# Optimization experiments

Measured on AMD Instinct MI355X. Metric: run time of the kernel, lower is better.

The kernel has to match this reference:

```python
"""Hybrid decoder trunk: DEPTH layers, each with parallel head groups (Hymba-style).

Each layer: RMSNorm -> one combined input projection whose columns are split into
  group A: 16-head LongNet-style dilated sliding-window attention, (window, dilation)
           branches (128,1), (512,4), (2048,16), keys gathered by stride, branches
           merged per position by their softmax denominators;
  group B: 16-query / 2-kv-head sliding-window (128) grouped-query attention with
           learned per-head attention sinks, computed in banded 128-blocks;
both with causal ALiBi penalties; per-group output RMSNorm, concatenation, one output
projection, residual add; then RMSNorm -> SwiGLU FFN -> residual add. Final RMSNorm.

Inputs: x (BATCH, SEQ, D_MODEL) float32 plus stacked per-layer weights.
Output: (BATCH, SEQ, D_MODEL).
"""
import jax, jax.numpy as jnp
from jax import lax

D_MODEL = 2048
BATCH = 4
SEQ = 2048
DEPTH = 4

HEAD_DIM = 64
N_HEADS_A = 16
N_HEADS_B = 16
N_KV_B = 2
REP_B = N_HEADS_B // N_KV_B
D_A = N_HEADS_A * HEAD_DIM
D_B = N_HEADS_B * HEAD_DIM
D_KV_B = N_KV_B * HEAD_DIM
D_MIX = D_A + D_B
IN_COLS = 3 * D_A + D_B + 2 * D_KV_B
N_ALIBI = N_HEADS_A + N_HEADS_B
DILATED_CFG = ((128, 1), (512, 4), (2048, 16))
SWA_WINDOW = 128
BLK = 128
D_FF = -(-(8 * D_MODEL) // (3 * 256)) * 256
EPS = 1e-6


def rmsnorm(x, g):
    xf = x.astype(jnp.float32)
    y = xf * lax.rsqrt(jnp.mean(xf * xf, axis=-1, keepdims=True) + EPS)
    return (y * g.astype(jnp.float32)).astype(x.dtype)


def alibi_slopes():
    idx = jnp.arange(N_ALIBI, dtype=jnp.float32)
    s = jnp.exp2(-8.0 * (idx + 1.0) / N_ALIBI)
    return s[0::2], s[1::2]


def banded_parts(q, k, v, slopes, max_dist, pos_scale):
    """Causal banded attention over a (sub)sequence, keys at sub-distance 0..max_dist.
    q: (N, G, R, L, Dh); k, v: (N, G, L, Dh); slopes: (G, R).
    Returns unnormalised numerator (N,G,R,L,Dh), row max and denominator (N,G,R,L,1)."""
    n, g, r, L, dh = q.shape
    nb = -(-L // BLK)
    pad = nb * BLK - L
    q = jnp.pad(q, ((0, 0), (0, 0), (0, 0), (0, pad), (0, 0)))
    k = jnp.pad(k, ((0, 0), (0, 0), (BLK, pad), (0, 0)))
    v = jnp.pad(v, ((0, 0), (0, 0), (BLK, pad), (0, 0)))
    qb = q.reshape(n, g, r, nb, BLK, dh)
    kb = k.reshape(n, g, nb + 1, BLK, dh)
    vb = v.reshape(n, g, nb + 1, BLK, dh)
    kw = jnp.concatenate([kb[:, :, :-1], kb[:, :, 1:]], axis=3)
    vw = jnp.concatenate([vb[:, :, :-1], vb[:, :, 1:]], axis=3)
    scores = jnp.einsum('ngrbqd,ngbkd->ngrbqk', qb, kw).astype(jnp.float32) * (dh ** -0.5)
    qi = jnp.arange(BLK)[:, None]
    ki = jnp.arange(2 * BLK)[None, :]
    dist = qi + BLK - ki
    key_pos = jnp.arange(nb)[:, None, None] * BLK + ki[None] - BLK
    valid = (dist >= 0) & (dist <= max_dist) & (key_pos >= 0)
    bias = -slopes.astype(jnp.float32)[:, :, None, None, None] * (dist * pos_scale).astype(jnp.float32)
    logits = jnp.where(valid, scores + bias, -jnp.inf)
    m = jnp.max(logits, axis=-1, keepdims=True)
    p = jnp.exp(logits - m)
    s = jnp.sum(p, axis=-1, keepdims=True)
    num = jnp.einsum('ngrbqk,ngbkd->ngrbqd', p, vw.astype(jnp.float32))
    num = num.reshape(n, g, r, nb * BLK, dh)[:, :, :, :L]
    m = m.reshape(n, g, r, nb * BLK, 1)[:, :, :, :L]
    s = s.reshape(n, g, r, nb * BLK, 1)[:, :, :, :L]
    return num, m, s


def dilated_attention(q, k, v, slopes):
    """q, k, v: (B, H, S, Dh); slopes: (H,). Returns (B, H, S, Dh) float32."""
    b, h, s_len, dh = q.shape
    nums, ms, ss = [], [], []
    for window, d in DILATED_CFG:
        ls = s_len // d

        def to_sub(t):
            return t.reshape(b, h, ls, d, dh).transpose(3, 0, 1, 2, 4).reshape(d * b, h, ls, dh)

        def from_sub(t):
            c = t.shape[-1]
            return t[:, :, 0].reshape(d, b, h, ls, c).transpose(1, 2, 3, 0, 4).reshape(b, h, s_len, c)

        num, m, sm = banded_parts(to_sub(q)[:, :, None], to_sub(k), to_sub(v),
                                  slopes[:, None], window // d, d)
        nums.append(from_sub(num))
        ms.append(from_sub(m))
        ss.append(from_sub(sm))
    m_all = jnp.maximum(jnp.maximum(ms[0], ms[1]), ms[2])
    w = [jnp.exp(mi - m_all) for mi in ms]
    numer = nums[0] * w[0] + nums[1] * w[1] + nums[2] * w[2]
    denom = ss[0] * w[0] + ss[1] * w[1] + ss[2] * w[2]
    return numer / denom


def swa_sink_attention(q, k, v, slopes, sinks):
    """q: (B, KV, R, S, Dh); k, v: (B, KV, S, Dh); slopes, sinks: (KV, R)."""
    num, m, s = banded_parts(q, k, v, slopes, SWA_WINDOW - 1, 1)
    sink = sinks.astype(jnp.float32)[None, :, :, None, None]
    m2 = jnp.maximum(m, sink)
    c = jnp.exp(m - m2)
    return (num * c) / (s * c + jnp.exp(sink - m2))


def setup_inputs(seed: int = 0) -> dict:
    key = jax.random.key(seed)
    ks = jax.random.split(key, 12)
    f32 = jnp.float32
    x = jax.random.normal(ks[0], (BATCH, SEQ, D_MODEL), f32)
    attn_norm = 1.0 + 0.05 * jax.random.normal(ks[1], (DEPTH, D_MODEL), f32)
    w_in = jax.random.normal(ks[2], (DEPTH, D_MODEL, IN_COLS), f32) * D_MODEL ** -0.5
    sinks = 0.5 * jax.random.normal(ks[3], (DEPTH, N_HEADS_B), f32)
    out_norm_a = 1.0 + 0.05 * jax.random.normal(ks[4], (DEPTH, D_A), f32)
    out_norm_b = 1.0 + 0.05 * jax.random.normal(ks[5], (DEPTH, D_B), f32)
    w_out = jax.random.normal(ks[6], (DEPTH, D_MIX, D_MODEL), f32) * D_MIX ** -0.5
    ffn_norm = 1.0 + 0.05 * jax.random.normal(ks[7], (DEPTH, D_MODEL), f32)
    w_gate = jax.random.normal(ks[8], (DEPTH, D_MODEL, D_FF), f32) * D_MODEL ** -0.5
    w_up = jax.random.normal(ks[9], (DEPTH, D_MODEL, D_FF), f32) * D_MODEL ** -0.5
    w_down = jax.random.normal(ks[10], (DEPTH, D_FF, D_MODEL), f32) * D_FF ** -0.5
    final_norm = 1.0 + 0.05 * jax.random.normal(ks[11], (D_MODEL,), f32)
    return {"x": x, "attn_norm": attn_norm, "w_in": w_in, "sinks": sinks,
            "out_norm_a": out_norm_a, "out_norm_b": out_norm_b, "w_out": w_out,
            "ffn_norm": ffn_norm, "w_gate": w_gate, "w_up": w_up, "w_down": w_down,
            "final_norm": final_norm}


def reference(x, attn_norm, w_in, sinks, out_norm_a, out_norm_b, w_out,
              ffn_norm, w_gate, w_up, w_down, final_norm):
    b, s_len, _ = x.shape
    slopes_a, slopes_b = alibi_slopes()
    slopes_b = slopes_b.reshape(N_KV_B, REP_B)
    for l in range(DEPTH):
        h = rmsnorm(x, attn_norm[l])
        proj = jnp.einsum('bsd,de->bse', h, w_in[l])
        c0, c1, c2 = D_A, 2 * D_A, 3 * D_A
        c3, c4 = c2 + D_B, c2 + D_B + D_KV_B
        qa = proj[..., :c0].reshape(b, s_len, N_HEADS_A, HEAD_DIM).transpose(0, 2, 1, 3)
        ka = proj[..., c0:c1].reshape(b, s_len, N_HEADS_A, HEAD_DIM).transpose(0, 2, 1, 3)
        va = proj[..., c1:c2].reshape(b, s_len, N_HEADS_A, HEAD_DIM).transpose(0, 2, 1, 3)
        qb = proj[..., c2:c3].reshape(b, s_len, N_KV_B, REP_B, HEAD_DIM).transpose(0, 2, 3, 1, 4)
        kb = proj[..., c3:c4].reshape(b, s_len, N_KV_B, HEAD_DIM).transpose(0, 2, 1, 3)
        vb = proj[..., c4:].reshape(b, s_len, N_KV_B, HEAD_DIM).transpose(0, 2, 1, 3)

        out_a = dilated_attention(qa, ka, va, slopes_a)
        out_a = out_a.transpose(0, 2, 1, 3).reshape(b, s_len, D_A).astype(x.dtype)
        out_b = swa_sink_attention(qb, kb, vb, slopes_b, sinks[l].reshape(N_KV_B, REP_B))
        out_b = out_b.transpose(0, 3, 1, 2, 4).reshape(b, s_len, D_B).astype(x.dtype)
        mix = jnp.concatenate([rmsnorm(out_a, out_norm_a[l]),
                               rmsnorm(out_b, out_norm_b[l])], axis=-1)
        x = x + jnp.einsum('bse,ed->bsd', mix, w_out[l])
        h = rmsnorm(x, ffn_norm[l])
        gate = jnp.einsum('bsd,df->bsf', h, w_gate[l])
        up = jnp.einsum('bsd,df->bsf', h, w_up[l])
        x = x + jnp.einsum('bsf,fd->bsd', jax.nn.silu(gate) * up, w_down[l])
    return rmsnorm(x, final_norm)
```

## Files before the change

kernel.hip:

```cpp
#include <hip/hip_runtime.h>
#include <hip/hip_cooperative_groups.h>
#include <cstdio>
#include <cstdint>
namespace cg = cooperative_groups;
namespace pg8 {
#define PG8_LAS __attribute__((address_space(3)))
typedef unsigned short bf16_t;
typedef short bf16x8 __attribute__((ext_vector_type(8)));
typedef float f32x4 __attribute__((ext_vector_type(4)));
typedef unsigned u32x4 __attribute__((ext_vector_type(4)));
constexpr int BM = 256, BK = 64, HALF = 128, HTB = HALF * BK * 2  , STAGE_BYTES = 8 * HTB, NXCD = 8, WGM = 8;

__host__ __device__ __forceinline__ int lds_byte(int r, int c) { const int st = (r >> 4) * 2 + (c >> 5), rr = r & 15, cc = c & 31, ob = rr * 64 + cc * 2; return st * 1024 + (ob ^ (((ob >> 9) & 1) << 5)); }
__host__ __device__ __forceinline__ void stage_rc(int b, int& R, int& C) { const int st = b / 1024, sb = b % 1024, swz = sb ^ (((sb >> 9) & 1) << 5); R = (st >> 1) * 16 + swz / 64; C = (st & 1) * 32 + (swz % 64) / 2; }
__host__ __device__ __forceinline__ int perm32(int rho) { const int n = rho >> 4, i = rho & 15; return 8 * (i >> 2) + 4 * n + (i & 3); }

struct Unit { int pm, pn; };
struct Gemm { const bf16_t* A; const bf16_t* Bt; int M, N, K; };

struct StaticOrder {
    int nM, nN, nwg, G, c;
    __host__ __device__ void init(int M, int N, int G_, int c_) { nM = M / BM; nN = N / BM; nwg = nM * nN; G = G_; c = c_; }
    __host__ __device__ bool next(int i, Unit& u) const {
        const long L = (long)i * G + c; if (L >= nwg) return false;
        int wgid = (int)L; { const int q = nwg / NXCD, r = nwg % NXCD, xcd = wgid % NXCD, off = wgid / NXCD; wgid = (xcd < r ? xcd * (q + 1) : r * (q + 1) + (xcd - r) * q) + off; }
        const int nig = WGM * nN, gid = wgid / nig, fm = gid * WGM, gsz = (nM - fm) < WGM ? (nM - fm) : WGM;
        u.pm = fm + ((wgid % nig) % gsz); u.pn = (wgid % nig) / gsz; return true;
    }
    __device__ __forceinline__ void a_ready(const Unit&) const {}
    __device__ __forceinline__ void done(const Unit&) const {}
};

__device__ __forceinline__ unsigned cvt_pk_bf16(float lo, float hi) { unsigned r; asm volatile("v_cvt_pk_bf16_f32 %0, %1, %2" : "=v"(r) : "v"(lo), "v"(hi)); return r; }
typedef float f32x2 __attribute__((ext_vector_type(2)));
template <class Epi, class Sched, bool ALIGN_EPI = false, bool SP2 = false>
__device__ __forceinline__ void gemm_phase(PG8_LAS unsigned char* lds, const Gemm g, const Sched& S, const Epi& E) {
    int tid_l = threadIdx.x; asm volatile("" : "+v"(tid_l));
    const int tid = tid_l, wid = __builtin_amdgcn_readfirstlane(tid >> 6), lane = tid & 63, wr = wid >> 2, wc = wid & 3, fr = lane & 15, fq = lane >> 4;
    const int K = g.K, nt = K / BK;
    unsigned voffA[2], voffB[2];
#pragma unroll
    for (int i = 0; i < 2; ++i) { int R, C; stage_rc(tid * 16 + i * 8192, R, C); const int Rb = Epi::PERM ? ((R & ~31) + perm32(R & 31)) : R;
        voffA[i] = (unsigned)(R * K + C) * 2u; voffB[i] = (unsigned)(Rb * K + C) * 2u; }
    const size_t kstep = (size_t)(BK * 2);
    const size_t hstep = (size_t)HALF * K * 2;
    const size_t tstep = 2 * hstep;
    const unsigned ldsw = (unsigned)wid * 1024u;
    const int aoff = lds_byte(wr * 64 + fr, fq * 8), boff = lds_byte(wc * 32 + fr, fq * 8);
#define PG8_SA(b, h) (((b) * 2 + (h)) * HTB)
#define PG8_SB(b, h) ((4 + (b) * 2 + (h)) * HTB)
#define PG8_STAGE(bufoff, gbase, voff) do { _Pragma("unroll") for (int _i = 0; _i < 2; ++_i) \
        __builtin_amdgcn_global_load_lds((const unsigned*)((const char*)(gbase) + (voff)[_i]), (PG8_LAS unsigned*)(lds + (bufoff) + ldsw + _i * 8192), 16, 0, 0); } while (0)
#define PG8_LDA(dst, b, h) do { _Pragma("unroll") for (int m = 0; m < 4; ++m) _Pragma("unroll") for (int k = 0; k < 2; ++k) dst[m][k] = *(const PG8_LAS bf16x8*)(lds + PG8_SA(b, h) + aoff + m * 2048 + k * 1024); } while (0)
#define PG8_LDB(dst, b, h) do { _Pragma("unroll") for (int n = 0; n < 2; ++n) _Pragma("unroll") for (int k = 0; k < 2; ++k) dst[n][k] = *(const PG8_LAS bf16x8*)(lds + PG8_SB(b, h) + boff + n * 2048 + k * 1024); } while (0)
#define PG8_MMA(ai, bj, At, Bt) do { __builtin_amdgcn_s_setprio(1); _Pragma("unroll") for (int m = 0; m < 4; ++m) _Pragma("unroll") for (int n = 0; n < 2; ++n) _Pragma("unroll") for (int k = 0; k < 2; ++k) \
        acc[ai][bj][m][n] = __builtin_amdgcn_mfma_f32_16x16x32_bf16(Bt[n][k], At[m][k], acc[ai][bj][m][n], 0, 0, 0); __builtin_amdgcn_s_setprio(0); } while (0)
#define PG8_WAIT_V(n) asm volatile("s_waitcnt vmcnt(" #n ")" ::: "memory")
#define PG8_WAIT_L(n) asm volatile("s_waitcnt lgkmcnt(" #n ")" ::: "memory")
#define PG8_BAR __builtin_amdgcn_s_barrier()
#define PG8_SCHED __builtin_amdgcn_sched_barrier(0)
    Unit cur, nxt; int ui = 0;
    if (!S.next(0, cur)) return;
    f32x4 acc[2][2][4][2];
#pragma unroll
    for (int a = 0; a < 2; ++a)
#pragma unroll
        for (int b = 0; b < 2; ++b)
#pragma unroll
            for (int m = 0; m < 4; ++m)
#pragma unroll
                for (int n = 0; n < 2; ++n) acc[a][b][m][n] = (f32x4){0.f, 0.f, 0.f, 0.f};
    bf16x8 At[4][2], B0[2][2], B1[2][2];
    const char* cA = (const char*)g.A + (size_t)cur.pm * tstep; const char* cB = (const char*)g.Bt + (size_t)cur.pn * tstep;
    S.a_ready(cur);
    if constexpr (SP2) {
        PG8_STAGE(PG8_SB(0, 0), cB, voffB); PG8_STAGE(PG8_SB(0, 1), cB + hstep, voffB); PG8_STAGE(PG8_SA(0, 0), cA, voffA); PG8_STAGE(PG8_SA(0, 1), cA + hstep, voffA);
        if (wr == 1) PG8_BAR;
        PG8_WAIT_V(2); PG8_BAR;
        PG8_STAGE(PG8_SB(1, 0), cB + kstep, voffB); PG8_STAGE(PG8_SA(1, 0), cA + kstep, voffA); PG8_STAGE(PG8_SB(1, 1), cB + hstep + kstep, voffB);
        PG8_WAIT_V(6); PG8_BAR;
    } else {
        PG8_STAGE(PG8_SB(0, 0), cB, voffB); PG8_STAGE(PG8_SA(0, 0), cA, voffA); PG8_STAGE(PG8_SB(0, 1), cB + hstep, voffB); PG8_STAGE(PG8_SA(0, 1), cA + hstep, voffA);
        if (wr == 1) PG8_BAR;
        PG8_WAIT_V(4); PG8_BAR;
        PG8_STAGE(PG8_SB(1, 0), cB + kstep, voffB); PG8_STAGE(PG8_SA(1, 0), cA + kstep, voffA); PG8_STAGE(PG8_SB(1, 1), cB + hstep + kstep, voffB);
        PG8_WAIT_V(6); PG8_BAR;
    }
    for (;;) {
        const bool has_next = S.next(ui + 1, nxt);
        const char* nA = has_next ? (const char*)g.A + (size_t)nxt.pm * tstep : cA; const char* nB = has_next ? (const char*)g.Bt + (size_t)nxt.pn * tstep : cB;
        for (int t = 0; t < nt; t += 2) {
            const bool last = (t == nt - 2);
            const char* a1 = cA + (size_t)(t + 1) * kstep;
            const char* a2 = last ? nA : cA + (size_t)(t + 2) * kstep; const char* b2 = last ? nB : cB + (size_t)(t + 2) * kstep;
            const char* a3 = a2 + kstep; const char* b3 = b2 + kstep;
            if (last && has_next) S.a_ready(nxt);
            if constexpr (SP2) {
            PG8_LDB(B0, 0, 0); PG8_LDB(B1, 0, 1); PG8_SCHED; PG8_LDA(At, 0, 0); PG8_STAGE(PG8_SA(1, 1), a1 + hstep, voffA);
            PG8_WAIT_V(8); PG8_WAIT_L(0); PG8_BAR; PG8_MMA(0, 0, At, B0); PG8_MMA(0, 1, At, B1); PG8_BAR; PG8_SCHED;
            PG8_LDA(At, 0, 1); PG8_STAGE(PG8_SB(0, 0), b2, voffB); PG8_STAGE(PG8_SB(0, 1), b2 + hstep, voffB); PG8_STAGE(PG8_SA(0, 0), a2, voffA);
            PG8_WAIT_V(8); PG8_WAIT_L(0); PG8_BAR; PG8_MMA(1, 0, At, B0); PG8_MMA(1, 1, At, B1); PG8_BAR; PG8_SCHED;
            PG8_LDB(B0, 1, 0); PG8_LDB(B1, 1, 1); PG8_SCHED; PG8_LDA(At, 1, 0); PG8_STAGE(PG8_SA(0, 1), a2 + hstep, voffA);
            PG8_WAIT_V(8); PG8_WAIT_L(0); PG8_BAR; PG8_MMA(0, 0, At, B0); PG8_MMA(0, 1, At, B1); PG8_BAR; PG8_SCHED;
            PG8_LDA(At, 1, 1); PG8_STAGE(PG8_SB(1, 0), b3, voffB); PG8_STAGE(PG8_SB(1, 1), b3 + hstep, voffB); PG8_STAGE(PG8_SA(1, 0), a3, voffA);
            PG8_WAIT_V(8); PG8_WAIT_L(0); PG8_BAR; PG8_MMA(1, 0, At, B0); PG8_MMA(1, 1, At, B1); PG8_BAR; PG8_SCHED;
            } else {
            PG8_LDB(B0, 0, 0); PG8_SCHED; PG8_LDA(At, 0, 0); PG8_STAGE(PG8_SA(1, 1), a1 + hstep, voffA);
            PG8_WAIT_L(8); PG8_BAR; PG8_WAIT_L(0); PG8_MMA(0, 0, At, B0); PG8_BAR; PG8_SCHED;
            PG8_LDB(B1, 0, 1); PG8_STAGE(PG8_SB(0, 0), b2, voffB);
            PG8_BAR; PG8_WAIT_L(0); PG8_MMA(0, 1, At, B1); PG8_BAR;
            PG8_LDA(At, 0, 1); PG8_STAGE(PG8_SA(0, 0), a2, voffA);
            PG8_BAR; PG8_WAIT_L(0); PG8_MMA(1, 0, At, B0); PG8_BAR; PG8_SCHED;
            PG8_STAGE(PG8_SB(0, 1), b2 + hstep, voffB);
            PG8_WAIT_V(6); PG8_BAR; PG8_MMA(1, 1, At, B1); PG8_BAR;
            PG8_LDB(B0, 1, 0); PG8_SCHED; PG8_LDA(At, 1, 0); PG8_STAGE(PG8_SA(0, 1), a2 + hstep, voffA);
            PG8_WAIT_L(8); PG8_BAR; PG8_WAIT_L(0); PG8_MMA(0, 0, At, B0); PG8_BAR; PG8_SCHED;
            PG8_LDB(B1, 1, 1); PG8_STAGE(PG8_SB(1, 0), b3, voffB);
            PG8_BAR; PG8_WAIT_L(0); PG8_MMA(0, 1, At, B1); PG8_BAR;
            PG8_LDA(At, 1, 1); PG8_STAGE(PG8_SA(1, 0), a3, voffA);
            PG8_BAR; PG8_WAIT_L(0); PG8_MMA(1, 0, At, B0); PG8_BAR; PG8_SCHED;
            PG8_STAGE(PG8_SB(1, 1), b3 + hstep, voffB);
            PG8_WAIT_V(6); PG8_BAR; PG8_MMA(1, 1, At, B1); PG8_BAR;
            }
        }
        if constexpr (ALIGN_EPI) { if (wr == 0) PG8_BAR; }
        if constexpr (!Epi::AFTER_DRAIN) { E(acc, cur, wr, wc, fr, fq); S.done(cur); }
        if (!has_next) break;
#pragma unroll
        for (int a = 0; a < 2; ++a)
#pragma unroll
            for (int b = 0; b < 2; ++b)
#pragma unroll
                for (int m = 0; m < 4; ++m)
#pragma unroll
                    for (int n = 0; n < 2; ++n) acc[a][b][m][n] = (f32x4){0.f, 0.f, 0.f, 0.f};
        cur = nxt; cA = nA; cB = nB; ++ui;
        if constexpr (ALIGN_EPI) { if (wr == 1) PG8_BAR; }
    }
    PG8_WAIT_V(0);
    if constexpr (!ALIGN_EPI) { if (wr == 0) PG8_BAR; }
    PG8_BAR;
    if constexpr (Epi::AFTER_DRAIN) { E.fused(acc, cur, wr, wc, fr, fq, lds, wid, lane); S.done(cur); }
#undef PG8_SA
#undef PG8_SB
#undef PG8_STAGE
#undef PG8_LDA
#undef PG8_LDB
#undef PG8_MMA
#undef PG8_WAIT_V
#undef PG8_WAIT_L
#undef PG8_BAR
#undef PG8_SCHED
}
}

#define LAS __attribute__((address_space(3)))
typedef unsigned short bf16;
typedef unsigned v4u __attribute__((ext_vector_type(4)));
typedef unsigned v2u __attribute__((ext_vector_type(2)));
typedef float f32x4 __attribute__((ext_vector_type(4)));
typedef short bf16x8 __attribute__((ext_vector_type(8)));
typedef short v4i16_t __attribute__((ext_vector_type(4)));

constexpr int BATCH = 4, SEQ = 2048, DM = 2048, DEPTH = 4;
constexpr int T = BATCH * SEQ;
constexpr int IN_COLS = 4352, DFF = 5632, NGU = 2 * DFF;
constexpr int C_QA = 0, C_KA = 1024, C_VA = 2048, C_QB = 3072, C_KB = 4096, C_VB = 4224;
constexpr float EPS = 1e-6f, LOG2E = 1.4426950408889634f;
constexpr int NWAVES = 8, NTHREADS = 512;
constexpr int LDS_BYTES = 136 * 1024;

constexpr size_t SZ_WIN = (size_t)IN_COLS * DM * 2, SZ_WOUT = (size_t)DM * DM * 2, SZ_WGU = (size_t)NGU * DM * 2, SZ_WDN = (size_t)DM * DFF * 2;
constexpr size_t WS_WIN = 0;
constexpr size_t WS_WOUT = WS_WIN + DEPTH * SZ_WIN;
constexpr size_t WS_WGU = WS_WOUT + DEPTH * SZ_WOUT;
constexpr size_t WS_WDN = WS_WGU + DEPTH * SZ_WGU;
constexpr size_t WS_XB = WS_WDN + DEPTH * SZ_WDN;
constexpr size_t WS_PROJ = WS_XB + (size_t)T * DM * 2;
constexpr size_t WS_OA = WS_PROJ + (size_t)T * IN_COLS * 2;
constexpr size_t WS_OB = WS_OA + 3 * (size_t)T * 1024 * 2;
constexpr size_t WS_MIX = WS_OB + (size_t)T * 1024 * 2;
constexpr size_t WS_ACT = WS_MIX + (size_t)T * DM * 2;
constexpr size_t WS_SSQ = WS_ACT + (size_t)T * DFF * 2;
constexpr size_t WS_MA = WS_SSQ + (size_t)T * 32 * 4;
constexpr size_t WS_LA = WS_MA + 3 * (size_t)T * 16 * 4;
constexpr size_t WS_BAR = WS_LA + 3 * (size_t)T * 16 * 4;
constexpr size_t BAR_BYTES = 16384;
constexpr size_t WS_END = WS_BAR + BAR_BYTES;
constexpr int MISC_OFF = 135168;

#define LDS_WAIT() asm volatile("s_waitcnt lgkmcnt(0)" ::: "memory")
__device__ __forceinline__ unsigned pkbf(float lo, float hi) { return pg8::cvt_pk_bf16(lo, hi); }
__device__ __forceinline__ float wave_sum(float v) {
#pragma unroll
    for (int o = 1; o < 64; o <<= 1) v += __shfl_xor(v, o);
    return v;
}
__device__ __forceinline__ float dot4(f32x4 v) { return (v[0] * v[0] + v[1] * v[1]) + (v[2] * v[2] + v[3] * v[3]); }

__device__ __forceinline__ void rows_rstd(float (&rs)[2][4], const float* ssq, int row0, int fq) {
    f32x4 pa[2][4], pb[2][4];
#pragma unroll
    for (int ai = 0; ai < 2; ++ai)
#pragma unroll
        for (int m = 0; m < 4; ++m) { const float* p = ssq + (size_t)(row0 + ai * 128 + m * 16) * 32 + 8 * fq; pa[ai][m] = *(const f32x4*)p; pb[ai][m] = *(const f32x4*)(p + 4); }
#pragma unroll
    for (int ai = 0; ai < 2; ++ai)
#pragma unroll
        for (int m = 0; m < 4; ++m) { const f32x4 a = pa[ai][m], b = pb[ai][m];
            float s = ((a[0] + a[1]) + (a[2] + a[3])) + ((b[0] + b[1]) + (b[2] + b[3]));
            s += __shfl_xor(s, 16); s += __shfl_xor(s, 32);
            rs[ai][m] = __builtin_amdgcn_rsqf(s * (1.0f / DM) + EPS); }
}
struct EpiScaleBf16 {
    static constexpr bool PERM = true, AFTER_DRAIN = false;
    bf16* O; int ldc; const float* ssq;
    __device__ __forceinline__ void operator()(const pg8::f32x4 (&acc)[2][2][4][2], const pg8::Unit& u, int wr, int wc, int fr, int fq) const {
        const int row0 = u.pm * 256 + wr * 64 + fr, col0 = u.pn * 256 + wc * 32 + 8 * fq;
        float rs[2][4]; rows_rstd(rs, ssq, row0, fq);
#pragma unroll
        for (int ai = 0; ai < 2; ++ai)
#pragma unroll
            for (int m = 0; m < 4; ++m) {
                const int row = row0 + ai * 128 + m * 16; bf16* rowp = O + (size_t)row * ldc + col0;
#pragma unroll
                for (int bj = 0; bj < 2; ++bj) { const f32x4 v0 = acc[ai][bj][m][0] * rs[ai][m], v1 = acc[ai][bj][m][1] * rs[ai][m];
                    v4u w; w.x = pkbf(v0[0], v0[1]); w.y = pkbf(v0[2], v0[3]); w.z = pkbf(v1[0], v1[1]); w.w = pkbf(v1[2], v1[3]);
                    *(v4u*)(rowp + bj * 128) = w; }
            }
    }
};
struct EpiSwiglu {
    static constexpr bool PERM = true, AFTER_DRAIN = false;
    bf16* O; const float* ssq;
    __device__ __forceinline__ void operator()(const pg8::f32x4 (&acc)[2][2][4][2], const pg8::Unit& u, int wr, int wc, int fr, int fq) const {
        const int row0 = u.pm * 256 + wr * 64 + fr, col0 = u.pn * 128 + wc * 32 + 8 * fq;
        float rs[2][4]; rows_rstd(rs, ssq, row0, fq);
#pragma unroll
        for (int ai = 0; ai < 2; ++ai)
#pragma unroll
            for (int m = 0; m < 4; ++m) {
                const int row = row0 + ai * 128 + m * 16; const float r1 = rs[ai][m];
                float a[8];
#pragma unroll
                for (int n = 0; n < 2; ++n)
#pragma unroll
                    for (int k = 0; k < 4; ++k) { const float g = acc[ai][0][m][n][k] * r1, up = acc[ai][1][m][n][k] * r1;
                        a[n * 4 + k] = g * __builtin_amdgcn_rcpf(1.0f + __builtin_amdgcn_exp2f(-g * LOG2E)) * up; }
                v4u w; w.x = pkbf(a[0], a[1]); w.y = pkbf(a[2], a[3]); w.z = pkbf(a[4], a[5]); w.w = pkbf(a[6], a[7]);
                *(v4u*)(O + (size_t)row * DFF + col0) = w;
            }
    }
};
struct EpiResid {
    static constexpr bool PERM = false, AFTER_DRAIN = false;
    float* x; bf16* xb; float* ssq;
    __device__ __forceinline__ void operator()(const pg8::f32x4 (&acc)[2][2][4][2], const pg8::Unit& u, int wr, int wc, int fr, int fq) const {
        const int row0 = u.pm * 256 + wr * 64 + fr, col0 = u.pn * 256 + wc * 32 + 4 * fq;
#pragma unroll
        for (int ai = 0; ai < 2; ++ai) {
            f32x4 xv[4][2][2];
#pragma unroll
            for (int m = 0; m < 4; ++m) { const float* xr = x + (size_t)(row0 + ai * 128 + m * 16) * DM + col0;
#pragma unroll
                for (int bj = 0; bj < 2; ++bj)
#pragma unroll
                    for (int n = 0; n < 2; ++n) xv[m][bj][n] = *(const f32x4*)(xr + bj * 128 + n * 16); }
#pragma unroll
            for (int m = 0; m < 4; ++m) {
                const int row = row0 + ai * 128 + m * 16; float* xr = x + (size_t)row * DM + col0; bf16* br = xb + (size_t)row * DM + col0; float ss = 0.f;
#pragma unroll
                for (int bj = 0; bj < 2; ++bj)
#pragma unroll
                    for (int n = 0; n < 2; ++n) { const int off = bj * 128 + n * 16; const f32x4 v = xv[m][bj][n] + acc[ai][bj][m][n];
                        *(f32x4*)(xr + off) = v; v2u w; w.x = pkbf(v[0], v[1]); w.y = pkbf(v[2], v[3]); *(v2u*)(br + off) = w; ss += dot4(v); }
                ss += __shfl_xor(ss, 16); ss += __shfl_xor(ss, 32);
                if (fq == 0) ssq[(size_t)row * 32 + u.pn * 4 + wc] = ss;
            }
        }
    }
};

__device__ __forceinline__ void p0_item(const float* __restrict__ W, int K, int N, bf16* WT, const float* g, int mode, LAS float* scr, int item, int lane) {
    const int nblk = N >> 6, kb = item / nblk, nb = item - kb * nblk, k0 = kb << 6, n0 = nb << 6;
    f32x4 v[16];
    const float* src = W + (size_t)(k0 + (lane >> 4)) * N + n0 + 4 * (lane & 15);
#pragma unroll
    for (int i = 0; i < 16; ++i) v[i] = *(const f32x4*)(src + (size_t)(4 * i) * N);
#pragma unroll
    for (int i = 0; i < 16; ++i) { LAS float* d = scr + (4 * i + (lane >> 4)) * 65 + 4 * (lane & 15); d[0] = v[i][0]; d[1] = v[i][1]; d[2] = v[i][2]; d[3] = v[i][3]; }
    LDS_WAIT();
    const int c = lane & 7;
    f32x4 g0 = {1.f, 1.f, 1.f, 1.f}, g1 = {1.f, 1.f, 1.f, 1.f};
    if (g) { g0 = *(const f32x4*)(g + k0 + 8 * c); g1 = *(const f32x4*)(g + k0 + 8 * c + 4); }
#pragma unroll
    for (int j = 0; j < 8; ++j) {
        const int n = (lane >> 3) + 8 * j; const LAS float* s = scr + (8 * c) * 65 + n;
        v4u o; o.x = pkbf(s[0] * g0[0], s[65] * g0[1]); o.y = pkbf(s[130] * g0[2], s[195] * g0[3]); o.z = pkbf(s[260] * g1[0], s[325] * g1[1]); o.w = pkbf(s[390] * g1[2], s[455] * g1[3]);
        const int nn = n0 + n; const int row = (mode == 0) ? nn : (((nn >> 7) << 8) + (nn & 127) + (mode == 2 ? 128 : 0));
        *(v4u*)(WT + (size_t)row * K + k0 + 8 * c) = o;
    }
    LDS_WAIT();
}

struct Args {
    const float* x; const float* attn_norm; const float* w_in; const float* sinks; const float* out_norm_a; const float* out_norm_b;
    const float* w_out; const float* ffn_norm; const float* w_gate; const float* w_up; const float* w_down; const float* final_norm;
    float* out; unsigned char* ws; int ph_lo, ph_hi;
};

__device__ __forceinline__ void p0_phase(const Args& a, LAS unsigned char* lds, int wave, int lane) {
    LAS float* scr = (LAS float*)(lds + wave * 16640);
    const int gw = blockIdx.x * NWAVES + wave, NGW = gridDim.x * NWAVES;
    constexpr int I_IN = (DM / 64) * (IN_COLS / 64), I_OUT = (DM / 64) * (DM / 64), I_G = (DM / 64) * (DFF / 64), I_D = (DFF / 64) * (DM / 64);
    constexpr int I_LAYER = I_IN + I_OUT + 2 * I_G + I_D;
    for (int it = gw; it < DEPTH * I_LAYER; it += NGW) {
        const int l = it / I_LAYER; int r = it - l * I_LAYER;
        if (r < I_IN) { p0_item(a.w_in + (size_t)l * DM * IN_COLS, DM, IN_COLS, (bf16*)(a.ws + WS_WIN + l * SZ_WIN), a.attn_norm + l * DM, 0, scr, r, lane); continue; } r -= I_IN;
        if (r < I_OUT) { p0_item(a.w_out + (size_t)l * DM * DM, DM, DM, (bf16*)(a.ws + WS_WOUT + l * SZ_WOUT), nullptr, 0, scr, r, lane); continue; } r -= I_OUT;
        if (r < I_G) { p0_item(a.w_gate + (size_t)l * DM * DFF, DM, DFF, (bf16*)(a.ws + WS_WGU + l * SZ_WGU), a.ffn_norm + l * DM, 1, scr, r, lane); continue; } r -= I_G;
        if (r < I_G) { p0_item(a.w_up + (size_t)l * DM * DFF, DM, DFF, (bf16*)(a.ws + WS_WGU + l * SZ_WGU), a.ffn_norm + l * DM, 2, scr, r, lane); continue; } r -= I_G;
        p0_item(a.w_down + (size_t)l * DFF * DM, DFF, DM, (bf16*)(a.ws + WS_WDN + l * SZ_WDN), nullptr, 0, scr, r, lane);
    }
    bf16* xb = (bf16*)(a.ws + WS_XB); float* ssq = (float*)(a.ws + WS_SSQ);
    for (int m = gw; m < T; m += NGW) {
        const f32x4* xr = (const f32x4*)(a.x + (size_t)m * DM) + lane; f32x4 v[8]; float ss = 0.f;
#pragma unroll
        for (int j = 0; j < 8; ++j) { v[j] = xr[64 * j]; ss += dot4(v[j]); }
        ss = wave_sum(ss);
        f32x4* orow = (f32x4*)(a.out + (size_t)m * DM) + lane; v2u* brow = (v2u*)(xb + (size_t)m * DM) + lane;
#pragma unroll
        for (int j = 0; j < 8; ++j) { orow[64 * j] = v[j]; v2u w; w.x = pkbf(v[j][0], v[j][1]); w.y = pkbf(v[j][2], v[j][3]); brow[64 * j] = w; }
        if (lane < 32) ssq[(size_t)m * 32 + lane] = (lane == 0) ? ss : 0.f;
    }
}

constexpr int KV_PITCH = 144, KV_ROWS = 272, LDS_KOFF = 0, LDS_VOFF = KV_ROWS * KV_PITCH;
constexpr int N_UNITS_A = 3 * 1024, N_UNITS = N_UNITS_A + 1024;
__device__ __forceinline__ v4i16_t vtr(const LAS unsigned char* p) { return __builtin_amdgcn_ds_read_tr16_b64_v4i16((LAS v4i16_t*)p); }

__device__ __forceinline__ void attn_unit(LAS unsigned char* lds, const bf16* __restrict__ proj, int idx, const float* sinks_l,
                                          bf16* oA, bf16* oB, float* mA, float* lA, int tid, int wave, int lane) {
    int d, b, r, qt, qcol, kcol, vcol, br, hh; float slope, maxd, sink_l2 = 0.f;
    if (idx < N_UNITS_A) {
        br = idx >> 10; const int rem = idx & 1023; d = (br == 0) ? 1 : (br == 1 ? 4 : 16);
        b = rem >> 8; hh = (rem >> 4) & 15; const int nqt = 16 / d, w16 = rem & 15; r = w16 / nqt; qt = w16 - r * nqt;
        qcol = C_QA + hh * 64; kcol = C_KA + hh * 64; vcol = C_VA + hh * 64;
        slope = __builtin_amdgcn_exp2f(-(float)(2 * hh + 1) * 0.25f); maxd = 128.f;
    } else {
        br = 3; const int rem = idx - N_UNITS_A; d = 1; r = 0;
        b = rem >> 8; const int g = (rem >> 7) & 1, rr = (rem >> 4) & 7; qt = rem & 15; hh = g * 8 + rr;
        qcol = C_QB + hh * 64; kcol = C_KB + g * 64; vcol = C_VB + g * 64;
        slope = __builtin_amdgcn_exp2f(-(float)(hh + 1) * 0.5f); maxd = 127.f;
        sink_l2 = sinks_l[hh] * LOG2E;
    }
    const float sl2 = slope * (float)d * LOG2E;
    const float C2 = 0.125f * LOG2E;
    const int fr = lane & 15, fq = lane >> 4;
    {
        const int c8 = tid & 7, r0 = tid >> 3;
#pragma unroll
        for (int i = 0; i < 4; ++i) {
            const int row = r0 + 64 * i, ks = 128 * qt - 128 + row;
            v4u kv = {0u, 0u, 0u, 0u}, vv = {0u, 0u, 0u, 0u};
            if (ks >= 0) { const bf16* p = proj + (size_t)(b * SEQ + r + d * ks) * IN_COLS + 8 * c8; kv = *(const v4u*)(p + kcol); vv = *(const v4u*)(p + vcol); }
            *(LAS v4u*)(lds + LDS_KOFF + row * KV_PITCH + 16 * c8) = kv;
            *(LAS v4u*)(lds + LDS_VOFF + row * KV_PITCH + 16 * c8) = vv;
        }
        if (tid < 128) { const int row = 256 + (tid >> 3); const v4u z = {0u, 0u, 0u, 0u};
            *(LAS v4u*)(lds + LDS_KOFF + row * KV_PITCH + 16 * c8) = z; *(LAS v4u*)(lds + LDS_VOFF + row * KV_PITCH + 16 * c8) = z; }
    }
    const int iq = 128 * qt + 16 * wave + fr;
    const size_t grow = (size_t)(b * SEQ + r + d * iq);
    const bf16* qp = proj + grow * IN_COLS + qcol + 8 * fq;
    const bf16x8 q0 = *(const bf16x8*)qp, q1 = *(const bf16x8*)(qp + 32);
    __syncthreads();
    f32x4 sc[9];
    {
        const LAS unsigned char* kb = lds + LDS_KOFF + (16 * wave + fr) * KV_PITCH + 16 * fq;
#pragma unroll
        for (int j = 0; j < 9; ++j) {
            const bf16x8 k0 = *(const LAS bf16x8*)(kb + j * 16 * KV_PITCH), k1 = *(const LAS bf16x8*)(kb + j * 16 * KV_PITCH + 64);
            f32x4 z = {0.f, 0.f, 0.f, 0.f};
            z = __builtin_amdgcn_mfma_f32_16x16x32_bf16(k0, q0, z, 0, 0, 0);
            sc[j] = __builtin_amdgcn_mfma_f32_16x16x32_bf16(k1, q1, z, 0, 0, 0);
        }
    }
    const float bl = (float)(fr - 4 * fq);
    const bool early = (qt == 0);
    float mx = -INFINITY;
#pragma unroll
    for (int j = 0; j < 9; ++j)
#pragma unroll
        for (int jj = 0; jj < 4; ++jj) {
            const float dist = (float)(128 - 16 * j - jj) + bl;
            float v = __builtin_fmaf(sc[j][jj], C2, -sl2 * dist);
            bool ok = true;
            if (j == 0) ok = dist <= maxd;
            if (j == 8) ok = dist >= 0.f;
            if (early && (wave + j < 8)) ok = false;
            v = ok ? v : -INFINITY; sc[j][jj] = v; mx = __builtin_fmaxf(mx, v);
        }
    mx = __builtin_fmaxf(mx, __shfl_xor(mx, 16)); mx = __builtin_fmaxf(mx, __shfl_xor(mx, 32));
    float lsum = 0.f;
#pragma unroll
    for (int j = 0; j < 9; ++j)
#pragma unroll
        for (int jj = 0; jj < 4; ++jj) { const float p = __builtin_amdgcn_exp2f(sc[j][jj] - mx); sc[j][jj] = p; lsum += p; }
    lsum += __shfl_xor(lsum, 16); lsum += __shfl_xor(lsum, 32);
    f32x4 o[4];
#pragma unroll
    for (int dt = 0; dt < 4; ++dt) o[dt] = (f32x4){0.f, 0.f, 0.f, 0.f};
    {
        const int q4 = (lane & 15) >> 2, p4 = lane & 3;
        const LAS unsigned char* vb = lds + LDS_VOFF + (16 * wave + 4 * fq + q4) * KV_PITCH + 8 * p4;
#pragma unroll
        for (int c = 0; c < 5; ++c) {
            v4u yw; yw.x = pkbf(sc[2 * c][0], sc[2 * c][1]); yw.y = pkbf(sc[2 * c][2], sc[2 * c][3]);
            if (c < 4) { yw.z = pkbf(sc[(c < 4) ? 2 * c + 1 : 0][0], sc[(c < 4) ? 2 * c + 1 : 0][1]); yw.w = pkbf(sc[(c < 4) ? 2 * c + 1 : 0][2], sc[(c < 4) ? 2 * c + 1 : 0][3]); }
            else { yw.z = 0u; yw.w = 0u; }
            const bf16x8 Y = __builtin_bit_cast(bf16x8, yw);
#pragma unroll
            for (int dt = 0; dt < 4; ++dt) {
                const v4i16_t lo = vtr(vb + (32 * c) * KV_PITCH + 32 * dt), hi = vtr(vb + (32 * c + 16) * KV_PITCH + 32 * dt);
                const bf16x8 X = {lo[0], lo[1], lo[2], lo[3], hi[0], hi[1], hi[2], hi[3]};
                o[dt] = __builtin_amdgcn_mfma_f32_16x16x32_bf16(X, Y, o[dt], 0, 0, 0);
            }
        }
    }
    float inv; bf16* op;
    if (br < 3) {
        inv = __builtin_amdgcn_rcpf(lsum);
        if (fq == 0) { mA[((size_t)br * T + grow) * 16 + hh] = mx; lA[((size_t)br * T + grow) * 16 + hh] = lsum; }
        op = oA + ((size_t)br * T + grow) * 1024 + hh * 64 + 4 * fq;
    } else {
        const float m2 = __builtin_fmaxf(mx, sink_l2), cf = __builtin_amdgcn_exp2f(mx - m2);
        inv = cf * __builtin_amdgcn_rcpf(lsum * cf + __builtin_amdgcn_exp2f(sink_l2 - m2));
        op = oB + grow * 1024 + hh * 64 + 4 * fq;
    }
#pragma unroll
    for (int dt = 0; dt < 4; ++dt) { v2u w; w.x = pkbf(o[dt][0] * inv, o[dt][1] * inv); w.y = pkbf(o[dt][2] * inv, o[dt][3] * inv); *(v2u*)(op + 16 * dt) = w; }
    __syncthreads();
}

__device__ __forceinline__ void merge_phase(const Args& a, int layer, int wave, int lane) {
    const bf16* oA = (const bf16*)(a.ws + WS_OA); const bf16* oB = (const bf16*)(a.ws + WS_OB);
    const float* mA = (const float*)(a.ws + WS_MA); const float* lA = (const float*)(a.ws + WS_LA);
    bf16* mix = (bf16*)(a.ws + WS_MIX);
    const float* gA = a.out_norm_a + layer * 1024 + lane * 16; const float* gB = a.out_norm_b + layer * 1024 + lane * 16;
    const int gw = blockIdx.x * NWAVES + wave, NGW = gridDim.x * NWAVES, ha = lane >> 2;
    for (int t = gw; t < T; t += NGW) {
        float wgt[3]; float mxx = -INFINITY;
#pragma unroll
        for (int i = 0; i < 3; ++i) { wgt[i] = mA[((size_t)i * T + t) * 16 + ha]; mxx = __builtin_fmaxf(mxx, wgt[i]); }
        float wsum = 0.f;
#pragma unroll
        for (int i = 0; i < 3; ++i) { wgt[i] = __builtin_amdgcn_exp2f(wgt[i] - mxx) * lA[((size_t)i * T + t) * 16 + ha]; wsum += wgt[i]; }
        const float winv = 1.0f / wsum;
        float acc[16];
#pragma unroll
        for (int k = 0; k < 16; ++k) acc[k] = 0.f;
#pragma unroll
        for (int i = 0; i < 3; ++i) {
            const v4u* p = (const v4u*)(oA + ((size_t)i * T + t) * 1024 + lane * 16); const float wi = wgt[i] * winv;
#pragma unroll
            for (int h2 = 0; h2 < 2; ++h2) { const v4u q = p[h2];
#pragma unroll
                for (int k = 0; k < 4; ++k) { acc[h2 * 8 + 2 * k] += wi * __uint_as_float(q[k] << 16); acc[h2 * 8 + 2 * k + 1] += wi * __uint_as_float(q[k] & 0xffff0000u); } }
        }
        float ss = 0.f;
#pragma unroll
        for (int k = 0; k < 16; ++k) ss += acc[k] * acc[k];
        ss = wave_sum(ss);
        float rs = __builtin_amdgcn_rsqf(ss * (1.0f / 1024.f) + EPS);
        {
            v4u o0, o1; const f32x4 g0 = *(const f32x4*)(gA), g1 = *(const f32x4*)(gA + 4), g2 = *(const f32x4*)(gA + 8), g3 = *(const f32x4*)(gA + 12);
            o0.x = pkbf(acc[0] * rs * g0[0], acc[1] * rs * g0[1]); o0.y = pkbf(acc[2] * rs * g0[2], acc[3] * rs * g0[3]);
            o0.z = pkbf(acc[4] * rs * g1[0], acc[5] * rs * g1[1]); o0.w = pkbf(acc[6] * rs * g1[2], acc[7] * rs * g1[3]);
            o1.x = pkbf(acc[8] * rs * g2[0], acc[9] * rs * g2[1]); o1.y = pkbf(acc[10] * rs * g2[2], acc[11] * rs * g2[3]);
            o1.z = pkbf(acc[12] * rs * g3[0], acc[13] * rs * g3[1]); o1.w = pkbf(acc[14] * rs * g3[2], acc[15] * rs * g3[3]);
            v4u* mp = (v4u*)(mix + (size_t)t * DM + lane * 16); mp[0] = o0; mp[1] = o1;
        }
        {
            const v4u* p = (const v4u*)(oB + (size_t)t * 1024 + lane * 16);
#pragma unroll
            for (int h2 = 0; h2 < 2; ++h2) { const v4u q = p[h2];
#pragma unroll
                for (int k = 0; k < 4; ++k) { acc[h2 * 8 + 2 * k] = __uint_as_float(q[k] << 16); acc[h2 * 8 + 2 * k + 1] = __uint_as_float(q[k] & 0xffff0000u); } }
            ss = 0.f;
#pragma unroll
            for (int k = 0; k < 16; ++k) ss += acc[k] * acc[k];
            ss = wave_sum(ss);
            rs = __builtin_amdgcn_rsqf(ss * (1.0f / 1024.f) + EPS);
            v4u o0, o1; const f32x4 g0 = *(const f32x4*)(gB), g1 = *(const f32x4*)(gB + 4), g2 = *(const f32x4*)(gB + 8), g3 = *(const f32x4*)(gB + 12);
            o0.x = pkbf(acc[0] * rs * g0[0], acc[1] * rs * g0[1]); o0.y = pkbf(acc[2] * rs * g0[2], acc[3] * rs * g0[3]);
            o0.z = pkbf(acc[4] * rs * g1[0], acc[5] * rs * g1[1]); o0.w = pkbf(acc[6] * rs * g1[2], acc[7] * rs * g1[3]);
            o1.x = pkbf(acc[8] * rs * g2[0], acc[9] * rs * g2[1]); o1.y = pkbf(acc[10] * rs * g2[2], acc[11] * rs * g2[3]);
            o1.z = pkbf(acc[12] * rs * g3[0], acc[13] * rs * g3[1]); o1.w = pkbf(acc[14] * rs * g3[2], acc[15] * rs * g3[3]);
            v4u* mp = (v4u*)(mix + (size_t)t * DM + 1024 + lane * 16); mp[0] = o0; mp[1] = o1;
        }
    }
}

__device__ __forceinline__ void final_phase(const Args& a, int wave, int lane) {
    const int gw = blockIdx.x * NWAVES + wave, NGW = gridDim.x * NWAVES;
    for (int m = gw; m < T; m += NGW) {
        f32x4* xr = (f32x4*)(a.out + (size_t)m * DM) + lane; const f32x4* gr = (const f32x4*)a.final_norm + lane; f32x4 v[8]; float ss = 0.f;
#pragma unroll
        for (int j = 0; j < 8; ++j) { v[j] = xr[64 * j]; ss += dot4(v[j]); }
        ss = wave_sum(ss);
        const float rs = __builtin_amdgcn_rsqf(ss * (1.0f / DM) + EPS);
#pragma unroll
        for (int j = 0; j < 8; ++j) xr[64 * j] = v[j] * rs * gr[64 * j];
    }
}


#define RLX_AGENT __ATOMIC_RELAXED, __HIP_MEMORY_SCOPE_AGENT
#define XB_TMO      128
#define XB_XCNT(j)  (256  + 64 * (j))
#define XB_XSUB(j)  (1280 + 64 * (j))
#define XB_XGEN(j)  (2304 + 64 * (j))
#define XB_TOP      3328
#define XB_TOPGEN   3392
#define XCD_BAR_WORDS 3456
#define XB_SPIN_CAP (1u << 18)

__device__ __forceinline__ unsigned xb_ld(unsigned* p)              { return __hip_atomic_load(p, __ATOMIC_RELAXED, __HIP_MEMORY_SCOPE_AGENT); }
__device__ __forceinline__ unsigned xb_add(unsigned* p, unsigned v) { return __hip_atomic_fetch_add(p, v, __ATOMIC_RELAXED, __HIP_MEMORY_SCOPE_AGENT); }
__device__ __forceinline__ unsigned xb_xcc_id() { return (unsigned)__builtin_amdgcn_s_getreg((3 << 11) | 20) & 0xFu; }
#define XB_SPIN(cond, bar) do { unsigned _sp = 0; while (cond) { __builtin_amdgcn_s_sleep(1); \
    if ((++_sp & 255u) == 0u) { if (xb_ld(&(bar)[XB_TMO])) break; if (_sp > XB_SPIN_CAP) { atomicAdd(&(bar)[XB_TMO], 1u); break; } } } } while (0)

struct XcdBarrier {
    unsigned* bar; unsigned x;
    volatile LAS unsigned* st;
};

__device__ __forceinline__ XcdBarrier xcd_barrier_post(unsigned* bar, volatile LAS unsigned* st) {
    XcdBarrier b; b.bar = bar; b.x = xb_xcc_id(); b.st = st;
    if (threadIdx.x == 0) (void)xb_add(&bar[XB_XCNT(b.x)], 1u);
    return b;
}
__device__ __forceinline__ void xcd_barrier_complete(unsigned* bar, unsigned x, unsigned& nloc, unsigned& nx) {
    const unsigned G = gridDim.x * gridDim.y * gridDim.z;
    unsigned sum, cnt, mine, sp = 0u;
    for (;;) {
        sum = 0u; cnt = 0u; mine = 0u;
#pragma unroll
        for (unsigned j = 0; j < 16; ++j) { const unsigned c = xb_ld(&bar[XB_XCNT(j)]); sum += c; cnt += (c > 0u) ? 1u : 0u; mine = (j == x) ? c : mine; }
        if (sum == G) break;
        __builtin_amdgcn_s_sleep(1);
        if ((++sp & 255u) == 0u) { if (xb_ld(&bar[XB_TMO])) break; if (sp > XB_SPIN_CAP) { atomicAdd(&bar[XB_TMO], 1u); break; } }
    }
    nloc = mine > 0u ? mine : 1u; nx = cnt > 0u ? cnt : 1u;
}

__device__ __forceinline__ void xcd_barrier(const XcdBarrier& b) {
    asm volatile("s_waitcnt vmcnt(0)" ::: "memory");
    __syncthreads();
    if (threadIdx.x == 0) {
        unsigned* bar = b.bar;
        __builtin_amdgcn_s_waitcnt(0);
        unsigned nloc = b.st[0], nx = b.st[1];
        if (nloc == 0u) { xcd_barrier_complete(bar, b.x, nloc, nx); b.st[0] = nloc; b.st[1] = nx; }
        const unsigned old = xb_add(&bar[XB_XSUB(b.x)], 1u);
        const unsigned gen = old / nloc;
        if (old + 1u == (gen + 1u) * nloc) {
            __builtin_amdgcn_fence(__ATOMIC_RELEASE, "agent");
            asm volatile("s_waitcnt vmcnt(0)" ::: "memory");
            const unsigned og = xb_add(&bar[XB_TOP], 1u);
            const unsigned tg = og / nx;
            if (og + 1u == (tg + 1u) * nx) xb_add(&bar[XB_TOPGEN], 1u);
            else XB_SPIN(xb_ld(&bar[XB_TOPGEN]) == tg, bar);
            __builtin_amdgcn_fence(__ATOMIC_ACQUIRE, "agent");
            xb_add(&bar[XB_XGEN(b.x)], 1u);
            asm volatile("s_waitcnt vmcnt(0)" ::: "memory");
        } else {
            XB_SPIN(xb_ld(&bar[XB_XGEN(b.x)]) == gen, bar);
            __builtin_amdgcn_fence(__ATOMIC_ACQUIRE, "agent");
            asm volatile("s_waitcnt vmcnt(0)" ::: "memory");
        }
    }
    __syncthreads();
}

#ifndef PROBE_DUP
#define PROBE_DUP -1
#endif
#ifndef PROBE_P0
#define PROBE_P0 0
#endif
constexpr int PL = 6 + (PROBE_DUP >= 0 ? 1 : 0), PH0 = 1 + PROBE_P0;
constexpr int N_PHASES = PH0 + 1 + PL * DEPTH;
__global__ void __launch_bounds__(NTHREADS, 2) fwd_megakernel(Args a) {
    extern __shared__ __attribute__((aligned(16))) unsigned char lds_raw[];
    cg::grid_group grid = cg::this_grid();
    LAS unsigned char* lds = (LAS unsigned char*)lds_raw;
    bf16* xb = (bf16*)(a.ws + WS_XB); bf16* proj = (bf16*)(a.ws + WS_PROJ); bf16* mix = (bf16*)(a.ws + WS_MIX); bf16* act = (bf16*)(a.ws + WS_ACT);
    float* ssq = (float*)(a.ws + WS_SSQ);
    volatile LAS unsigned* MISC = (volatile LAS unsigned*)(lds + MISC_OFF);
    if (threadIdx.x < 32) MISC[threadIdx.x] = 0u;
    __syncthreads();
    XcdBarrier bar = xcd_barrier_post((unsigned*)(a.ws + WS_BAR), MISC + 8);
    for (int ph = a.ph_lo; ph < a.ph_hi; ++ph) {
        int tid_l = threadIdx.x; asm volatile("" : "+v"(tid_l));
        const int tid = tid_l, lane = tid & 63, wave = __builtin_amdgcn_readfirstlane(tid >> 6);
        if (ph < PH0) p0_phase(a, lds, wave, lane);
        else if (ph == N_PHASES - 1) final_phase(a, wave, lane);
        else {
            const int l = (ph - PH0) / PL, kq = (ph - PH0) - PL * l, k = (PROBE_DUP >= 0 && kq > PROBE_DUP) ? kq - 1 : kq;
            if (k == 0) {
                pg8::Gemm g{xb, (const bf16*)(a.ws + WS_WIN + l * SZ_WIN), T, IN_COLS, DM}; pg8::StaticOrder S; S.init(T, IN_COLS, (int)gridDim.x, (int)blockIdx.x);
                EpiScaleBf16 E{proj, IN_COLS, ssq};
                pg8::gemm_phase<EpiScaleBf16, pg8::StaticOrder, true, true>(lds, g, S, E);
            } else if (k == 1) {
                for (int idx = blockIdx.x; idx < N_UNITS; idx += gridDim.x)
                    attn_unit(lds, proj, idx, a.sinks + l * 16, (bf16*)(a.ws + WS_OA), (bf16*)(a.ws + WS_OB), (float*)(a.ws + WS_MA), (float*)(a.ws + WS_LA), tid, wave, lane);
            } else if (k == 2) {
                merge_phase(a, l, wave, lane);
            } else if (k == 3) {
                pg8::Gemm g{mix, (const bf16*)(a.ws + WS_WOUT + l * SZ_WOUT), T, DM, DM}; pg8::StaticOrder S; S.init(T, DM, (int)gridDim.x, (int)blockIdx.x);
                EpiResid E{a.out, xb, ssq};
                pg8::gemm_phase<EpiResid, pg8::StaticOrder, false, true>(lds, g, S, E);
            } else if (k == 4) {
                pg8::Gemm g{xb, (const bf16*)(a.ws + WS_WGU + l * SZ_WGU), T, NGU, DM}; pg8::StaticOrder S; S.init(T, NGU, (int)gridDim.x, (int)blockIdx.x);
                EpiSwiglu E{act, ssq};
                pg8::gemm_phase<EpiSwiglu, pg8::StaticOrder, true, true>(lds, g, S, E);
            } else {
                pg8::Gemm g{act, (const bf16*)(a.ws + WS_WDN + l * SZ_WDN), T, DM, DFF}; pg8::StaticOrder S; S.init(T, DM, (int)gridDim.x, (int)blockIdx.x);
                EpiResid E{a.out, xb, ssq};
                pg8::gemm_phase<EpiResid, pg8::StaticOrder, false, true>(lds, g, S, E);
            }
        }
        if (ph + 1 < a.ph_hi) { if (ph == 0) grid.sync(); else xcd_barrier(bar); }
    }
}

extern "C" void kernel_launch(void* const* d_in, const int* in_sizes, int n_in, void* d_out, int out_size, void* d_ws, size_t ws_size, hipStream_t stream) {
    static int grid = 0;
    if (grid == 0) {
        if (n_in != 12 || in_sizes[0] != T * DM || out_size != T * DM || ws_size < WS_END) { fprintf(stderr, "kernel_launch: unexpected shapes (n_in %d, out %d, ws %zu < %zu)\n", n_in, out_size, ws_size, (size_t)WS_END); grid = -1; return; }
        int dev = 0, cus = 0, per_cu = 0;
        if (hipGetDevice(&dev) != hipSuccess || hipDeviceGetAttribute(&cus, hipDeviceAttributeMultiprocessorCount, dev) != hipSuccess) { grid = -1; return; }
        if (hipFuncSetAttribute((const void*)fwd_megakernel, hipFuncAttributeMaxDynamicSharedMemorySize, LDS_BYTES) != hipSuccess) { fprintf(stderr, "kernel_launch: hipFuncSetAttribute failed\n"); grid = -1; return; }
        if (hipOccupancyMaxActiveBlocksPerMultiprocessor(&per_cu, (const void*)fwd_megakernel, NTHREADS, LDS_BYTES) != hipSuccess || per_cu < 1) per_cu = 1;
        (void)hipGetLastError();
        grid = cus * per_cu;
    }
    if (grid < 0) return;
    if (hipMemsetAsync((unsigned char*)d_ws + WS_BAR, 0, BAR_BYTES, stream) != hipSuccess) { fprintf(stderr, "kernel_launch: memset of the barrier words failed\n"); return; }
    Args a{};
    a.x = (const float*)d_in[0]; a.attn_norm = (const float*)d_in[1]; a.w_in = (const float*)d_in[2]; a.sinks = (const float*)d_in[3];
    a.out_norm_a = (const float*)d_in[4]; a.out_norm_b = (const float*)d_in[5]; a.w_out = (const float*)d_in[6]; a.ffn_norm = (const float*)d_in[7];
    a.w_gate = (const float*)d_in[8]; a.w_up = (const float*)d_in[9]; a.w_down = (const float*)d_in[10]; a.final_norm = (const float*)d_in[11];
    a.out = (float*)d_out; a.ws = (unsigned char*)d_ws; a.ph_lo = 0; a.ph_hi = N_PHASES;
    void* args[] = {&a};
    const hipError_t e = hipLaunchCooperativeKernel((const void*)fwd_megakernel, dim3(grid), dim3(NTHREADS), args, LDS_BYTES, stream);
    if (e != hipSuccess) fprintf(stderr, "kernel_launch: cooperative launch failed: %s (grid %d)\n", hipGetErrorString(e), grid);
}
```

Measured before the change: 3.668 ms.

## Prefetch next attention unit's K/V/Q into registers while computing current

```diff
diff --git a/kernel.hip b/kernel.hip
--- a/kernel.hip
+++ b/kernel.hip
@@ -339,42 +339,42 @@
 constexpr int N_UNITS_A = 3 * 1024, N_UNITS = N_UNITS_A + 1024;
 __device__ __forceinline__ v4i16_t vtr(const LAS unsigned char* p) { return __builtin_amdgcn_ds_read_tr16_b64_v4i16((LAS v4i16_t*)p); }
 
-__device__ __forceinline__ void attn_unit(LAS unsigned char* lds, const bf16* __restrict__ proj, int idx, const float* sinks_l,
-                                          bf16* oA, bf16* oB, float* mA, float* lA, int tid, int wave, int lane) {
-    int d, b, r, qt, qcol, kcol, vcol, br, hh; float slope, maxd, sink_l2 = 0.f;
+struct AU { int d, b, r, qt, qcol, kcol, vcol, br, hh; };
+__device__ __forceinline__ void au_decode(int idx, AU& u) {
     if (idx < N_UNITS_A) {
-        br = idx >> 10; const int rem = idx & 1023; d = (br == 0) ? 1 : (br == 1 ? 4 : 16);
-        b = rem >> 8; hh = (rem >> 4) & 15; const int nqt = 16 / d, w16 = rem & 15; r = w16 / nqt; qt = w16 - r * nqt;
-        qcol = C_QA + hh * 64; kcol = C_KA + hh * 64; vcol = C_VA + hh * 64;
-        slope = __builtin_amdgcn_exp2f(-(float)(2 * hh + 1) * 0.25f); maxd = 128.f;
+        u.br = idx >> 10; const int rem = idx & 1023; u.d = (u.br == 0) ? 1 : (u.br == 1 ? 4 : 16);
+        u.b = rem >> 8; u.hh = (rem >> 4) & 15; const int nqt = 16 / u.d, w16 = rem & 15; u.r = w16 / nqt; u.qt = w16 - u.r * nqt;
+        u.qcol = C_QA + u.hh * 64; u.kcol = C_KA + u.hh * 64; u.vcol = C_VA + u.hh * 64;
     } else {
-        br = 3; const int rem = idx - N_UNITS_A; d = 1; r = 0;
-        b = rem >> 8; const int g = (rem >> 7) & 1, rr = (rem >> 4) & 7; qt = rem & 15; hh = g * 8 + rr;
-        qcol = C_QB + hh * 64; kcol = C_KB + g * 64; vcol = C_VB + g * 64;
-        slope = __builtin_amdgcn_exp2f(-(float)(hh + 1) * 0.5f); maxd = 127.f;
-        sink_l2 = sinks_l[hh] * LOG2E;
-    }
+        u.br = 3; const int rem = idx - N_UNITS_A; u.d = 1; u.r = 0;
+        u.b = rem >> 8; const int g = (rem >> 7) & 1, rr = (rem >> 4) & 7; u.qt = rem & 15; u.hh = g * 8 + rr;
+        u.qcol = C_QB + u.hh * 64; u.kcol = C_KB + g * 64; u.vcol = C_VB + g * 64;
+    }
+}
+__device__ __forceinline__ void au_load(const bf16* __restrict__ proj, const float* sinks_l, const AU& u, int tid, int wave, int lane, v4u (&kr)[4], v4u (&vr)[4], bf16x8& q0, bf16x8& q1, float& sink) {
+    const int c8 = tid & 7, r0 = tid >> 3;
+#pragma unroll
+    for (int i = 0; i < 4; ++i) {
+        const int row = r0 + 64 * i; int ks = 128 * u.qt - 128 + row; ks = ks < 0 ? 0 : ks;
+        const bf16* p = proj + (size_t)(u.b * SEQ + u.r + u.d * ks) * IN_COLS + 8 * c8; kr[i] = *(const v4u*)(p + u.kcol); vr[i] = *(const v4u*)(p + u.vcol);
+    }
+    const int iq = 128 * u.qt + 16 * wave + (lane & 15);
+    const bf16* qp = proj + (size_t)(u.b * SEQ + u.r + u.d * iq) * IN_COLS + u.qcol + 8 * (lane >> 4);
+    q0 = *(const bf16x8*)qp; q1 = *(const bf16x8*)(qp + 32);
+    sink = sinks_l[u.hh];
+}
+
+__device__ __forceinline__ void attn_compute(LAS unsigned char* lds, const AU& u, const bf16x8 q0, const bf16x8 q1, const float sink,
+                                             bf16* oA, bf16* oB, float* mA, float* lA, int wave, int lane) {
+    const int d = u.d, qt = u.qt, br = u.br, hh = u.hh;
+    float slope, maxd, sink_l2 = 0.f;
+    if (br < 3) { slope = __builtin_amdgcn_exp2f(-(float)(2 * hh + 1) * 0.25f); maxd = 128.f; }
+    else { slope = __builtin_amdgcn_exp2f(-(float)(hh + 1) * 0.5f); maxd = 127.f; sink_l2 = sink * LOG2E; }
     const float sl2 = slope * (float)d * LOG2E;
     const float C2 = 0.125f * LOG2E;
     const int fr = lane & 15, fq = lane >> 4;
-    {
-        const int c8 = tid & 7, r0 = tid >> 3;
-#pragma unroll
-        for (int i = 0; i < 4; ++i) {
-            const int row = r0 + 64 * i, ks = 128 * qt - 128 + row;
-            v4u kv = {0u, 0u, 0u, 0u}, vv = {0u, 0u, 0u, 0u};
-            if (ks >= 0) { const bf16* p = proj + (size_t)(b * SEQ + r + d * ks) * IN_COLS + 8 * c8; kv = *(const v4u*)(p + kcol); vv = *(const v4u*)(p + vcol); }
-            *(LAS v4u*)(lds + LDS_KOFF + row * KV_PITCH + 16 * c8) = kv;
-            *(LAS v4u*)(lds + LDS_VOFF + row * KV_PITCH + 16 * c8) = vv;
-        }
-        if (tid < 128) { const int row = 256 + (tid >> 3); const v4u z = {0u, 0u, 0u, 0u};
-            *(LAS v4u*)(lds + LDS_KOFF + row * KV_PITCH + 16 * c8) = z; *(LAS v4u*)(lds + LDS_VOFF + row * KV_PITCH + 16 * c8) = z; }
-    }
     const int iq = 128 * qt + 16 * wave + fr;
-    const size_t grow = (size_t)(b * SEQ + r + d * iq);
-    const bf16* qp = proj + grow * IN_COLS + qcol + 8 * fq;
-    const bf16x8 q0 = *(const bf16x8*)qp, q1 = *(const bf16x8*)(qp + 32);
-    __syncthreads();
+    const size_t grow = (size_t)(u.b * SEQ + u.r + d * iq);
     f32x4 sc[9];
     {
         const LAS unsigned char* kb = lds + LDS_KOFF + (16 * wave + fr) * KV_PITCH + 16 * fq;
@@ -440,7 +440,30 @@
     }
 #pragma unroll
     for (int dt = 0; dt < 4; ++dt) { v2u w; w.x = pkbf(o[dt][0] * inv, o[dt][1] * inv); w.y = pkbf(o[dt][2] * inv, o[dt][3] * inv); *(v2u*)(op + 16 * dt) = w; }
-    __syncthreads();
+}
+
+__device__ __forceinline__ void attn_phase(LAS unsigned char* lds, const bf16* __restrict__ proj, const float* sinks_l,
+                                           bf16* oA, bf16* oB, float* mA, float* lA, int tid, int wave, int lane) {
+    int idx = blockIdx.x;
+    if (idx >= N_UNITS) return;
+    AU cur, nxt; v4u kr[4], vr[4]; bf16x8 q0, q1; float sink;
+    au_decode(idx, cur); au_load(proj, sinks_l, cur, tid, wave, lane, kr, vr, q0, q1, sink);
+    const int c8 = tid & 7, r0 = tid >> 3;
+    if (tid < 128) { const int row = 256 + r0; const v4u z = {0u, 0u, 0u, 0u};
+        *(LAS v4u*)(lds + LDS_KOFF + row * KV_PITCH + 16 * c8) = z; *(LAS v4u*)(lds + LDS_VOFF + row * KV_PITCH + 16 * c8) = z; }
+    for (;;) {
+#pragma unroll
+        for (int i = 0; i < 4; ++i) { const int row = r0 + 64 * i; const bool valid = (128 * cur.qt - 128 + row) >= 0; const v4u z = {0u, 0u, 0u, 0u};
+            *(LAS v4u*)(lds + LDS_KOFF + row * KV_PITCH + 16 * c8) = valid ? kr[i] : z; *(LAS v4u*)(lds + LDS_VOFF + row * KV_PITCH + 16 * c8) = valid ? vr[i] : z; }
+        const bf16x8 cq0 = q0, cq1 = q1; const float csink = sink;
+        __syncthreads();
+        const int nidx = idx + (int)gridDim.x; const bool has_next = nidx < N_UNITS;
+        if (has_next) { au_decode(nidx, nxt); au_load(proj, sinks_l, nxt, tid, wave, lane, kr, vr, q0, q1, sink); }
+        attn_compute(lds, cur, cq0, cq1, csink, oA, oB, mA, lA, wave, lane);
+        __syncthreads();
+        if (!has_next) break;
+        cur = nxt; idx = nidx;
+    }
 }
 
 __device__ __forceinline__ void merge_phase(const Args& a, int layer, int wave, int lane) {
@@ -615,8 +638,7 @@
                 EpiScaleBf16 E{proj, IN_COLS, ssq};
                 pg8::gemm_phase<EpiScaleBf16, pg8::StaticOrder, true, true>(lds, g, S, E);
             } else if (k == 1) {
-                for (int idx = blockIdx.x; idx < N_UNITS; idx += gridDim.x)
-                    attn_unit(lds, proj, idx, a.sinks + l * 16, (bf16*)(a.ws + WS_OA), (bf16*)(a.ws + WS_OB), (float*)(a.ws + WS_MA), (float*)(a.ws + WS_LA), tid, wave, lane);
+                attn_phase(lds, proj, a.sinks + l * 16, (bf16*)(a.ws + WS_OA), (bf16*)(a.ws + WS_OB), (float*)(a.ws + WS_MA), (float*)(a.ws + WS_LA), tid, wave, lane);
             } else if (k == 2) {
                 merge_phase(a, l, wave, lane);
             } else if (k == 3) {
```

Result: no change. 3.666 ms (-0.0%).
